# Kernel optimization log

Measured on AMD Instinct MI355X. Metric: run time of the kernel, lower is better.

The kernel has to match this reference:

```python
"""Interleaved hybrid decoder trunk: stick-breaking attention / chunked causal spatial-gating MLP,
each followed by a causal depthwise-conv gated FFN, DeepNorm post-LayerNorm residuals.

Inputs:  x (BATCH, SEQ, D_MODEL) float32 plus per-layer parameters (stacked by sub-layer type).
Output:  (BATCH, SEQ, D_MODEL).
Layer i uses token mixer (i mod 2): 0 = stick-breaking attention, 1 = chunked gMLP spatial gating.
"""
import jax, jax.numpy as jnp
from jax import lax

D_MODEL = 1024
BATCH = 32
SEQ = 2048
DEPTH = 4

N_MIXERS = 2
SB_HEADS = 16
SB_HEAD_DIM = D_MODEL // SB_HEADS
Q_BLOCK = 128
GMLP_WIDTH = 2 * D_MODEL
GMLP_GROUPS = 8
GMLP_CHUNK = 128
D_FF = ((8 * D_MODEL // 3 + 127) // 128) * 128
CONV_WIDTH = 3
LN_EPS = 1e-5
DEEPNORM_ALPHA = (2 * DEPTH) ** 0.25
DEEPNORM_BETA = (8 * DEPTH) ** -0.25
N_ATTN_LAYERS = (DEPTH + 1) // 2
N_GMLP_LAYERS = DEPTH // 2


def layer_norm(h, g, b):
    hf = h.astype(jnp.float32)
    mu = jnp.mean(hf, axis=-1, keepdims=True)
    var = jnp.mean(jnp.square(hf - mu), axis=-1, keepdims=True)
    y = (hf - mu) * lax.rsqrt(var + LN_EPS)
    return (y * g.astype(jnp.float32) + b.astype(jnp.float32)).astype(h.dtype)


def stick_breaking_attention(h, w_in, w_out):
    """h: (B,S,D). A[t,s] = beta_ts * prod_{s<j<t}(1-beta_tj), strictly causal, no positions."""
    B, S, _ = h.shape
    qkv = (h @ w_in).reshape(B, S, 3, SB_HEADS, SB_HEAD_DIM)
    q = jnp.transpose(qkv[:, :, 0], (0, 2, 1, 3))
    k = jnp.transpose(qkv[:, :, 1], (0, 2, 1, 3))
    v = jnp.transpose(qkv[:, :, 2], (0, 2, 1, 3))
    scale = SB_HEAD_DIM ** -0.5
    outs = []
    for blk in range(S // Q_BLOCK):
        q0 = blk * Q_BLOCK
        k_end = q0 + Q_BLOCK
        qb = q[:, :, q0:k_end]
        kb = k[:, :, :k_end]
        vb = v[:, :, :k_end]
        z = jnp.einsum('bhqd,bhkd->bhqk', qb, kb).astype(jnp.float32) * scale
        t_idx = q0 + jnp.arange(Q_BLOCK)[:, None]
        s_idx = jnp.arange(k_end)[None, :]
        causal = s_idx < t_idx
        log_beta = jax.nn.log_sigmoid(z)
        log_one_minus = jnp.where(causal, jax.nn.log_sigmoid(-z), 0.0)
        suffix = lax.cumsum(log_one_minus, axis=3, reverse=True) - log_one_minus
        a = jnp.where(causal, jnp.exp(log_beta + suffix), 0.0)
        outs.append(jnp.einsum('bhqk,bhkd->bhqd', a.astype(vb.dtype), vb))
    o = jnp.concatenate(outs, axis=2)
    o = jnp.transpose(o, (0, 2, 1, 3)).reshape(B, S, D_MODEL)
    return o @ w_out


def chunked_spatial_gating(h, w_in, ln_g, ln_b, w_s, b_s, w_out):
    """gMLP spatial gating within 128-position chunks, causal lower-triangular W_s per channel group."""
    B, S, _ = h.shape
    zz = jax.nn.gelu(h @ w_in)
    u, v = zz[..., :GMLP_WIDTH], zz[..., GMLP_WIDTH:]
    v = layer_norm(v, ln_g, ln_b)
    v = v.reshape(B, S // GMLP_CHUNK, GMLP_CHUNK, GMLP_GROUPS, GMLP_WIDTH // GMLP_GROUPS)
    tri = jnp.tril(jnp.ones((GMLP_CHUNK, GMLP_CHUNK), dtype=bool))
    w_causal = jnp.where(tri[None], w_s, 0.0).astype(v.dtype)
    s = jnp.einsum('gts,bnsgc->bntgc', w_causal, v)
    s = s + jnp.transpose(b_s, (1, 0))[None, None, :, :, None].astype(s.dtype)
    s = s.reshape(B, S, GMLP_WIDTH)
    return (u * s) @ w_out


def causal_depthwise_conv(a, w, b):
    """a: (B,S,C); w: (CONV_WIDTH,C); y[t] = sum_k w[k] * a[t-(CONV_WIDTH-1)+k] + b."""
    S = a.shape[1]
    pad = CONV_WIDTH - 1
    ap = jnp.pad(a, ((0, 0), (pad, 0), (0, 0)))
    y = b
    for tap in range(CONV_WIDTH):
        y = y + w[tap] * ap[:, tap:tap + S]
    return y


def conv_gated_ffn(h, w_up, conv_w, conv_b, w_down):
    a = h @ w_up
    a = causal_depthwise_conv(a, conv_w, conv_b)
    gate, val = a[..., :D_FF], a[..., D_FF:]
    return (jax.nn.silu(gate) * val) @ w_down


def setup_inputs(seed: int = 0) -> dict:
    key = jax.random.key(seed)
    ks = jax.random.split(key, 20)
    f32 = jnp.float32
    D, E, G, C, F = D_MODEL, GMLP_WIDTH, GMLP_GROUPS, GMLP_CHUNK, D_FF
    nrm = lambda k, shape, std: jax.random.normal(k, shape, f32) * std
    x = nrm(ks[0], (BATCH, SEQ, D), 1.0)
    attn_qk = nrm(ks[1], (N_ATTN_LAYERS, D, 2 * D), D ** -0.5)
    attn_v = nrm(ks[2], (N_ATTN_LAYERS, D, D), D ** -0.5 * DEEPNORM_BETA)
    attn_w_in = jnp.concatenate([attn_qk, attn_v], axis=-1)
    attn_w_out = nrm(ks[3], (N_ATTN_LAYERS, D, D), D ** -0.5 * DEEPNORM_BETA)
    gmlp_w_in = nrm(ks[4], (N_GMLP_LAYERS, D, 2 * E), D ** -0.5)
    gmlp_ln_g = 1.0 + nrm(ks[5], (N_GMLP_LAYERS, E), 0.02)
    gmlp_ln_b = nrm(ks[6], (N_GMLP_LAYERS, E), 0.02)
    gmlp_w_s = nrm(ks[7], (N_GMLP_LAYERS, G, C, C), C ** -0.5)
    gmlp_b_s = 1.0 + nrm(ks[8], (N_GMLP_LAYERS, G, C), 0.02)
    gmlp_w_out = nrm(ks[9], (N_GMLP_LAYERS, E, D), E ** -0.5 * DEEPNORM_BETA)
    ffn_w_up = nrm(ks[10], (DEPTH, D, 2 * F), D ** -0.5)
    ffn_conv_w = nrm(ks[11], (DEPTH, CONV_WIDTH, 2 * F), CONV_WIDTH ** -0.5)
    ffn_conv_b = nrm(ks[12], (DEPTH, 2 * F), 0.01)
    ffn_w_down = nrm(ks[13], (DEPTH, F, D), F ** -0.5 * DEEPNORM_BETA)
    ln_mix_g = 1.0 + nrm(ks[14], (DEPTH, D), 0.02)
    ln_mix_b = nrm(ks[15], (DEPTH, D), 0.02)
    ln_ffn_g = 1.0 + nrm(ks[16], (DEPTH, D), 0.02)
    ln_ffn_b = nrm(ks[17], (DEPTH, D), 0.02)
    return {"x": x, "attn_w_in": attn_w_in, "attn_w_out": attn_w_out,
            "gmlp_w_in": gmlp_w_in, "gmlp_ln_g": gmlp_ln_g, "gmlp_ln_b": gmlp_ln_b,
            "gmlp_w_s": gmlp_w_s, "gmlp_b_s": gmlp_b_s, "gmlp_w_out": gmlp_w_out,
            "ffn_w_up": ffn_w_up, "ffn_conv_w": ffn_conv_w, "ffn_conv_b": ffn_conv_b,
            "ffn_w_down": ffn_w_down, "ln_mix_g": ln_mix_g, "ln_mix_b": ln_mix_b,
            "ln_ffn_g": ln_ffn_g, "ln_ffn_b": ln_ffn_b}


def reference(x, attn_w_in, attn_w_out, gmlp_w_in, gmlp_ln_g, gmlp_ln_b, gmlp_w_s, gmlp_b_s,
              gmlp_w_out, ffn_w_up, ffn_conv_w, ffn_conv_b, ffn_w_down,
              ln_mix_g, ln_mix_b, ln_ffn_g, ln_ffn_b):
    h = x
    for i in range(DEPTH):
        j = i // N_MIXERS
        if i % N_MIXERS == 0:
            m = stick_breaking_attention(h, attn_w_in[j], attn_w_out[j])
        else:
            m = chunked_spatial_gating(h, gmlp_w_in[j], gmlp_ln_g[j], gmlp_ln_b[j],
                                       gmlp_w_s[j], gmlp_b_s[j], gmlp_w_out[j])
        h = layer_norm(DEEPNORM_ALPHA * h + m, ln_mix_g[i], ln_mix_b[i])
        f = conv_gated_ffn(h, ffn_w_up[i], ffn_conv_w[i], ffn_conv_b[i], ffn_w_down[i])
        h = layer_norm(DEEPNORM_ALPHA * h + f, ln_ffn_g[i], ln_ffn_b[i])
    return h
```

## Files before the change

kernel.hip:

```cpp
#include <hip/hip_runtime.h>
#include <hip/hip_cooperative_groups.h>
#include <cstdio>
#include <cstdint>
namespace cg = cooperative_groups;
__device__ __forceinline__ int opaque_tid() { int t = threadIdx.x; asm volatile("" : "+v"(t)); return t; }
namespace pg8 {
#define PG8_LAS __attribute__((address_space(3)))
typedef unsigned short bf16_t;
typedef short bf16x8 __attribute__((ext_vector_type(8)));
typedef float f32x4 __attribute__((ext_vector_type(4)));
typedef unsigned u32x4 __attribute__((ext_vector_type(4)));
constexpr int BM = 256, BK = 64, HALF = 128, HTB = HALF * BK * 2  , STAGE_BYTES = 8 * HTB, NXCD = 8, WGM = 8;

__host__ __device__ __forceinline__ int lds_byte(int r, int c) { const int st = (r >> 4) * 2 + (c >> 5), rr = r & 15, cc = c & 31, ob = rr * 64 + cc * 2; return st * 1024 + (ob ^ (((ob >> 9) & 1) << 5)); }
__host__ __device__ __forceinline__ void stage_rc(int b, int& R, int& C) { const int st = b / 1024, sb = b % 1024, swz = sb ^ (((sb >> 9) & 1) << 5); R = (st >> 1) * 16 + swz / 64; C = (st & 1) * 32 + (swz % 64) / 2; }
__host__ __device__ __forceinline__ int perm32(int rho) { const int n = rho >> 4, i = rho & 15; return 8 * (i >> 2) + 4 * n + (i & 3); }

struct Unit { int pm, pn; };
struct Gemm { const bf16_t* A; const bf16_t* Bt; int M, N, K; };

struct StaticOrder {
    int nM, nN, nwg, G, c, rev = 0;
    __host__ __device__ void init(int M, int N, int G_, int c_) { nM = M / BM; nN = N / BM; nwg = nM * nN; G = G_; c = c_; }
    __host__ __device__ bool next(int i, Unit& u) const {
        if ((long)i * G + c >= nwg) return false;
        const long L = (long)(rev ? (nwg / G - 1 - i) : i) * G + c;
        int wgid = (int)L; { const int q = nwg / NXCD, r = nwg % NXCD, xcd = wgid % NXCD, off = wgid / NXCD; wgid = (xcd < r ? xcd * (q + 1) : r * (q + 1) + (xcd - r) * q) + off; }
        const int nig = WGM * nN, gid = wgid / nig, fm = gid * WGM, gsz = (nM - fm) < WGM ? (nM - fm) : WGM;
        u.pm = fm + ((wgid % nig) % gsz); u.pn = (wgid % nig) / gsz; return true;
    }
    __device__ __forceinline__ void a_ready(const Unit&) const {}
    __device__ __forceinline__ void done(const Unit&) const {}
};
__device__ __forceinline__ unsigned cvt_pk_bf16(float lo, float hi) { unsigned r; asm volatile("v_cvt_pk_bf16_f32 %0, %1, %2" : "=v"(r) : "v"(lo), "v"(hi)); return r; }
typedef float f32x2 __attribute__((ext_vector_type(2)));
typedef unsigned u32x2e __attribute__((ext_vector_type(2)));
__device__ __forceinline__ float gelu_tanh(float x) {
    const float t = x * (-2.302208198f + (-0.1029432397f) * x * x);
    return x * __builtin_amdgcn_rcpf(1.0f + __builtin_amdgcn_exp2f(t));
}
struct EpiBf16 {
    static constexpr bool PERM = true, AFTER_DRAIN = false;
    bf16_t* O; int ldc; int act; int split_cols; size_t split_stride; float scale0;
    __device__ __forceinline__ void operator()(const f32x4 (&acc)[2][2][4][2], const Unit& u, int wr, int wc, int fr, int fq) const {
        const int row0 = u.pm * BM + wr * 64 + fr; int colt = u.pn * BM; bf16_t* base = O;
        float sc = 1.f; if (split_cols) { const int t = colt / split_cols; base += (size_t)t * split_stride; colt -= t * split_cols; if (t == 0) sc = scale0; }
        const int col0 = colt + wc * 32 + 8 * fq;
#pragma unroll
        for (int ai = 0; ai < 2; ++ai)
#pragma unroll
            for (int m = 0; m < 4; ++m) { bf16_t* rowp = base + (size_t)(row0 + ai * HALF + m * 16) * ldc + col0;
#pragma unroll
                for (int bj = 0; bj < 2; ++bj) { f32x4 v0 = acc[ai][bj][m][0], v1 = acc[ai][bj][m][1];
                    if (act) { v0 = (f32x4){gelu_tanh(v0[0]), gelu_tanh(v0[1]), gelu_tanh(v0[2]), gelu_tanh(v0[3])};
                               v1 = (f32x4){gelu_tanh(v1[0]), gelu_tanh(v1[1]), gelu_tanh(v1[2]), gelu_tanh(v1[3])}; }
                    v0 = v0 * sc; v1 = v1 * sc; u32x4 w; w.x = cvt_pk_bf16(v0[0], v0[1]); w.y = cvt_pk_bf16(v0[2], v0[3]); w.z = cvt_pk_bf16(v1[0], v1[1]); w.w = cvt_pk_bf16(v1[2], v1[3]);
                    *(u32x4*)(rowp + bj * HALF) = w; } }
    }
};
struct EpiRes {
    static constexpr bool PERM = false, AFTER_DRAIN = false;
    const float* base; float* out; int ldc; float alpha;
    __device__ __forceinline__ void operator()(const f32x4 (&acc)[2][2][4][2], const Unit& u, int wr, int wc, int fr, int fq) const {
        const int col0 = u.pn * BM + wc * 32 + 4 * fq;
#pragma unroll
        for (int ai = 0; ai < 2; ++ai)
#pragma unroll
            for (int m = 0; m < 4; ++m) { const size_t off = (size_t)(u.pm * BM + ai * HALF + wr * 64 + m * 16 + fr) * ldc + col0;
#pragma unroll
                for (int bj = 0; bj < 2; ++bj)
#pragma unroll
                    for (int n = 0; n < 2; ++n) { const f32x4 bs = *(const f32x4*)(base + off + bj * HALF + n * 16);
                        *(f32x4*)(out + off + bj * HALF + n * 16) = bs * alpha + acc[ai][bj][m][n]; }
                asm volatile("" ::: "memory"); }
    }
};

template <int CTRL> __device__ __forceinline__ float dpp_mov(float old, float src) {
    return __builtin_bit_cast(float, __builtin_amdgcn_update_dpp(__builtin_bit_cast(int, old), __builtin_bit_cast(int, src), CTRL, 0xf, 0xf, false));
}
struct SeqOrder {
    int G, c;
    __device__ bool next(int i, Unit& u) const { if (i >= 22) return false; int it, step;
        if (i < 16) { it = c + G * (i >> 3); step = i & 7; } else { const int v = 6 * c + (i - 16); it = 512 + (v >> 3); step = v & 7; }
        u.pn = it >> 5; u.pm = 8 * (it & 31) + step; return true; }
    __device__ __forceinline__ void a_ready(const Unit&) const {}
    __device__ __forceinline__ void done(const Unit&) const {}
};
struct EpiConv {
    static constexpr bool PERM = true, AFTER_DRAIN = false;
    bf16_t* O; const float* cw; const float* cb; PG8_LAS unsigned char* hl; int ldo, ncol2, nfeat; float* ht;
    __device__ __forceinline__ void operator()(const f32x4 (&acc)[2][2][4][2], const Unit& u, int wr, int wc, int fr, int fq) const {
        const int lcol = wc * 32 + 8 * fq;
        { const int t = opaque_tid();
          if (t < 256) { const int p = t >> 5, ch = t & 31, pp = p & 3; const float* src = (pp < 3 ? cw + pp * ncol2 : cb) + (p >> 2) * nfeat + 128 * u.pn + 4 * ch;
              *(PG8_LAS f32x4*)(hl + 10240 + (p * 128 + 4 * ch) * 4) = *(const f32x4*)src; } }
        float* const htu = ht + (size_t)(u.pm * 22 + u.pn) * 1024;
        if (fr >= 14) {
#pragma unroll
            for (int ai = 0; ai < 2; ++ai) { const int k = 2 * ai + wr;
                if (k < 3) { PG8_LAS unsigned char* hp = hl + k * 2048 + (fr - 14) * 1024 + lcol * 4;
#pragma unroll
                    for (int bj = 0; bj < 2; ++bj)
#pragma unroll
                        for (int n = 0; n < 2; ++n) *(PG8_LAS f32x4*)(hp + bj * 512 + n * 16) = acc[ai][bj][3][n]; }
                else {
#pragma unroll
                    for (int bj = 0; bj < 2; ++bj)
#pragma unroll
                        for (int n = 0; n < 2; ++n) *(f32x4*)(htu + (2 + fr - 14) * 256 + bj * 128 + lcol + 4 * n) = acc[ai][bj][3][n]; } }
        }
        if (wr == 0 && fr < 2) {
#pragma unroll
            for (int bj = 0; bj < 2; ++bj)
#pragma unroll
                for (int n = 0; n < 2; ++n) *(f32x4*)(htu + fr * 256 + bj * 128 + lcol + 4 * n) = acc[0][bj][0][n];
        }
        asm volatile("s_waitcnt lgkmcnt(0)" ::: "memory"); __builtin_amdgcn_s_barrier(); asm volatile("" ::: "memory");
#pragma unroll
        for (int n = 0; n < 2; ++n) {
            const int f = 128 * u.pn + lcol + 4 * n;
            PG8_LAS const float* const wl = (PG8_LAS const float*)(hl + 10240) + lcol + 4 * n;
            const f32x4 wg0 = *(PG8_LAS const f32x4*)(wl), wg1 = *(PG8_LAS const f32x4*)(wl + 128), wg2 = *(PG8_LAS const f32x4*)(wl + 256), bg = *(PG8_LAS const f32x4*)(wl + 384);
            const f32x4 wv0 = *(PG8_LAS const f32x4*)(wl + 512), wv1 = *(PG8_LAS const f32x4*)(wl + 640), wv2 = *(PG8_LAS const f32x4*)(wl + 768), bv = *(PG8_LAS const f32x4*)(wl + 896);
#pragma unroll
            for (int ai = 0; ai < 2; ++ai) {
                const int k = 2 * ai + wr;
                const int rslot = k > 0 ? k - 1 : 0;
                PG8_LAS const unsigned char* hp = hl + rslot * 2048 + (lcol + 4 * n) * 4;
                f32x4 hg2 = *(PG8_LAS const f32x4*)hp, hv2 = *(PG8_LAS const f32x4*)(hp + 512), hg1 = *(PG8_LAS const f32x4*)(hp + 1024), hv1 = *(PG8_LAS const f32x4*)(hp + 1536);
                if (k == 0) { hg2 = (f32x4){0.f, 0.f, 0.f, 0.f}; hv2 = hg2; hg1 = hg2; hv1 = hg2; }
#pragma unroll
                for (int m = 0; m < 4; ++m) {
                    float r[4];
#pragma unroll
                    for (int e = 0; e < 4; ++e) {
                        const float xg = acc[ai][0][m][n][e], xv = acc[ai][1][m][n][e];
                        float o1g, o2g, o1v, o2v;
                        if (m == 0) { o1g = hg1[e]; o2g = fr == 0 ? hg2[e] : hg1[e]; o1v = hv1[e]; o2v = fr == 0 ? hv2[e] : hv1[e]; }
                        else { const float pgv = acc[ai][0][m > 0 ? m - 1 : 0][n][e], pvv = acc[ai][1][m > 0 ? m - 1 : 0][n][e];
// ... 142 lines not shown
        const char* nA = has_next ? (const char*)g.A + (size_t)nxt.pm * tstep : cA; const char* nB = has_next ? (const char*)g.Bt + (size_t)nxt.pn * tstep : cB;
        for (int t = 0; t < nt; t += 2) {
            const bool last = (t == nt - 2);
            const char* a1 = cA + (size_t)(t + 1) * kstep;
            const char* a2 = last ? nA : cA + (size_t)(t + 2) * kstep; const char* b2 = last ? nB : cB + (size_t)(t + 2) * kstep;
            const char* a3 = a2 + kstep; const char* b3 = b2 + kstep;
            if (last && has_next) S.a_ready(nxt);
            if constexpr (SP2) {
            PG8_LDB(B0, 0, 0); PG8_LDB(B1, 0, 1); PG8_SCHED; PG8_LDA(At, 0, 0); PG8_STAGE(PG8_SA(1, 1), a1 + hstep, voffA);
            PG8_WAIT_V(8); PG8_WAIT_L(0); PG8_BAR; PG8_MMA(0, 0, At, B0); PG8_MMA(0, 1, At, B1); PG8_BAR; PG8_SCHED;
            PG8_LDA(At, 0, 1); PG8_STAGE(PG8_SB(0, 0), b2, voffB); PG8_STAGE(PG8_SB(0, 1), b2 + hstep, voffB); PG8_STAGE(PG8_SA(0, 0), a2, voffA);
            PG8_WAIT_V(8); PG8_WAIT_L(0); PG8_BAR; PG8_MMA(1, 0, At, B0); PG8_MMA(1, 1, At, B1); PG8_BAR; PG8_SCHED;
            PG8_LDB(B0, 1, 0); PG8_LDB(B1, 1, 1); PG8_SCHED; PG8_LDA(At, 1, 0); PG8_STAGE(PG8_SA(0, 1), a2 + hstep, voffA);
            PG8_WAIT_V(8); PG8_WAIT_L(0); PG8_BAR; PG8_MMA(0, 0, At, B0); PG8_MMA(0, 1, At, B1); PG8_BAR; PG8_SCHED;
            PG8_LDA(At, 1, 1); PG8_STAGE(PG8_SB(1, 0), b3, voffB); PG8_STAGE(PG8_SB(1, 1), b3 + hstep, voffB); PG8_STAGE(PG8_SA(1, 0), a3, voffA);
            PG8_WAIT_V(8); PG8_WAIT_L(0); PG8_BAR; PG8_MMA(1, 0, At, B0); PG8_MMA(1, 1, At, B1); PG8_BAR; PG8_SCHED;
            } else {
            PG8_LDB(B0, 0, 0); PG8_SCHED; PG8_LDA(At, 0, 0); PG8_STAGE(PG8_SA(1, 1), a1 + hstep, voffA);
            PG8_WAIT_L(8); PG8_BAR; PG8_WAIT_L(0); PG8_MMA(0, 0, At, B0); PG8_BAR; PG8_SCHED;
            PG8_LDB(B1, 0, 1); PG8_STAGE(PG8_SB(0, 0), b2, voffB);
            PG8_BAR; PG8_WAIT_L(0); PG8_MMA(0, 1, At, B1); PG8_BAR;
            PG8_LDA(At, 0, 1); PG8_STAGE(PG8_SA(0, 0), a2, voffA);
            PG8_BAR; PG8_WAIT_L(0); PG8_MMA(1, 0, At, B0); PG8_BAR; PG8_SCHED;
            PG8_STAGE(PG8_SB(0, 1), b2 + hstep, voffB);
            PG8_WAIT_V(6); PG8_BAR; PG8_MMA(1, 1, At, B1); PG8_BAR;
            PG8_LDB(B0, 1, 0); PG8_SCHED; PG8_LDA(At, 1, 0); PG8_STAGE(PG8_SA(0, 1), a2 + hstep, voffA);
            PG8_WAIT_L(8); PG8_BAR; PG8_WAIT_L(0); PG8_MMA(0, 0, At, B0); PG8_BAR; PG8_SCHED;
            PG8_LDB(B1, 1, 1); PG8_STAGE(PG8_SB(1, 0), b3, voffB);
            PG8_BAR; PG8_WAIT_L(0); PG8_MMA(0, 1, At, B1); PG8_BAR;
            PG8_LDA(At, 1, 1); PG8_STAGE(PG8_SA(1, 0), a3, voffA);
            PG8_BAR; PG8_WAIT_L(0); PG8_MMA(1, 0, At, B0); PG8_BAR; PG8_SCHED;
            PG8_STAGE(PG8_SB(1, 1), b3 + hstep, voffB);
            PG8_WAIT_V(6); PG8_BAR; PG8_MMA(1, 1, At, B1); PG8_BAR;
            }
        }
        if constexpr (ALIGN_EPI) { if (wr == 0) PG8_BAR; }
        if constexpr (!Epi::AFTER_DRAIN) { E(acc, cur, wr, wc, fr, fq); S.done(cur); }
        if (!has_next) break;
#pragma unroll
        for (int a = 0; a < 2; ++a)
#pragma unroll
            for (int b = 0; b < 2; ++b)
#pragma unroll
                for (int m = 0; m < 4; ++m)
#pragma unroll
                    for (int n = 0; n < 2; ++n) acc[a][b][m][n] = (f32x4){0.f, 0.f, 0.f, 0.f};
        cur = nxt; cA = nA; cB = nB; ++ui;
        if constexpr (ALIGN_EPI) { if (wr == 1) PG8_BAR; }
    }
    PG8_WAIT_V(0);
    if constexpr (!ALIGN_EPI) { if (wr == 0) PG8_BAR; }
    PG8_BAR;
    if constexpr (Epi::AFTER_DRAIN) { E.fused(acc, cur, wr, wc, fr, fq, lds, wid, lane); S.done(cur); }
#undef PG8_SA
#undef PG8_SB
#undef PG8_STAGE
#undef PG8_LDA
#undef PG8_LDB
#undef PG8_MMA
#undef PG8_WAIT_V
#undef PG8_WAIT_L
#undef PG8_BAR
#undef PG8_SCHED
}
}

constexpr int NB = 32, SEQ = 2048, DM = 1024, NTOK = NB * SEQ;
constexpr int NH = 16, HD = 64, GW = 2048, GG = 8, GC = 128, FF = 2816, FF2 = 5632, DEPTH = 4;
constexpr float LN_EPS = 1e-5f;
constexpr float DN_ALPHA = 1.681792830507429f;
constexpr int HALF_TOK = NTOK / 2;

constexpr size_t MiB = 1u << 20;
constexpr size_t WS_ATTN_IN = 0, WS_ATTN_OUT = 12 * MiB, WS_GMLP_IN = 16 * MiB, WS_GMLP_OUT = 32 * MiB, WS_FFN_UP = 40 * MiB, WS_FFN_DOWN = 84 * MiB, WS_WS = 106 * MiB;
constexpr size_t WS_MS = 110 * MiB;
constexpr size_t WS_CTL = 107 * MiB;
constexpr size_t WS_ST = 108 * MiB;
constexpr size_t WS_HB = 112 * MiB;
constexpr size_t WS_R = 240 * MiB;
constexpr size_t WS_Q = WS_R, WS_K = WS_R + 128 * MiB, WS_V = WS_R + 256 * MiB, WS_O = WS_R + 384 * MiB;
constexpr size_t WS_ZZ = WS_R, WS_GT = WS_R + 512 * MiB;
constexpr size_t WS_HT = WS_R + 400 * MiB;
constexpr size_t WS_G = WS_R;
constexpr size_t WS_END = 1008 * MiB;

constexpr int LDS_BYTES = 147456;

#define LAS __attribute__((address_space(3)))
typedef unsigned short bf16;
typedef unsigned u32x4 __attribute__((ext_vector_type(4)));
typedef unsigned u32x2 __attribute__((ext_vector_type(2)));
typedef float f32x4 __attribute__((ext_vector_type(4)));
typedef float f32x16 __attribute__((ext_vector_type(16)));
typedef short bf16x8 __attribute__((ext_vector_type(8)));
typedef short s16x4 __attribute__((ext_vector_type(4)));

__device__ __forceinline__ unsigned pk2(float lo, float hi) { return pg8::cvt_pk_bf16(lo, hi); }
__device__ __forceinline__ float bflo(unsigned w) { return __uint_as_float(w << 16); }
__device__ __forceinline__ float bfhi(unsigned w) { return __uint_as_float(w & 0xffff0000u); }
__device__ __forceinline__ float wave_sum(float v) {
#pragma unroll
    for (int o = 1; o < 64; o <<= 1) v += __shfl_xor(v, o);
    return v;
}
__device__ __forceinline__ s16x4 vtr(LAS const unsigned char* p) { return __builtin_bit_cast(s16x4, __builtin_amdgcn_ds_read_tr16_b64_v4i16((LAS s16x4*)p)); }

__device__ __forceinline__ void transpose_item(const float* W, int K, int N, bf16* WT, int perm, LAS float* scr, int item, int lane) {
    const int nblk = N / 32, kb = item / nblk, nb = item % nblk, k0 = 64 * kb, n0 = 32 * nb;
    int r0 = n0;
    if (perm) { const int bj = n0 / FF, f0 = n0 - bj * FF; r0 = (f0 >> 7) * 256 + bj * 128 + (f0 & 127); }
#pragma unroll 8
    for (int i = 0; i < 32; ++i) { const int kk = 2 * i + (lane >> 5); scr[kk * 33 + (lane & 31)] = W[(size_t)(k0 + kk) * N + n0 + (lane & 31)]; }
    asm volatile("s_waitcnt lgkmcnt(0)" ::: "memory");
    const int c = lane & 7;
#pragma unroll
    for (int j = 0; j < 4; ++j) { const int n = (lane >> 3) + 8 * j; const LAS float* s = scr + (8 * c) * 33 + n;
        u32x4 o; o.x = pk2(s[0 * 33], s[1 * 33]); o.y = pk2(s[2 * 33], s[3 * 33]); o.z = pk2(s[4 * 33], s[5 * 33]); o.w = pk2(s[6 * 33], s[7 * 33]);
        *(u32x4*)(WT + (size_t)(r0 + n) * K + k0 + 8 * c) = o; }
    asm volatile("s_waitcnt lgkmcnt(0)" ::: "memory");
}

struct Args { const float* in[17]; float* out; unsigned char* ws; };

__device__ __forceinline__ void ln_apply(const float* Y, float* Yo, bf16* HB, const float* st, float* ms, const float* gam, const float* bet, int gw, int ngw, int lane) {
    f32x4 g4[4], b4[4];
#pragma unroll
    for (int j = 0; j < 4; ++j) { g4[j] = ((const f32x4*)gam)[lane + 64 * j]; b4[j] = ((const f32x4*)bet)[lane + 64 * j]; }
    for (int m = gw; m < NTOK; m += ngw) {
        const f32x4* yr = (const f32x4*)(Y + (size_t)m * DM) + lane;
        f32x4 v[4];
#pragma unroll
        for (int j = 0; j < 4; ++j) v[j] = yr[64 * j];
        const f32x4 a = *(const f32x4*)(st + (size_t)m * 8), b = *(const f32x4*)(st + (size_t)m * 8 + 4);
        const float s = (a[0] + a[2]) + (b[0] + b[2]), q = (a[1] + a[3]) + (b[1] + b[3]);
        const float mean = s * (1.f / DM), rstd = 1.f / sqrtf(q * (1.f / DM) - mean * mean + LN_EPS);
        if (lane == 0) { ms[(size_t)m * 2] = mean; ms[(size_t)m * 2 + 1] = rstd; }
        u32x2* o8 = (u32x2*)(HB + (size_t)m * DM) + lane;
#pragma unroll
        for (int j = 0; j < 4; ++j) { const f32x4 o = (v[j] - mean) * rstd * g4[j] + b4[j]; if (Yo) ((f32x4*)(Yo + (size_t)m * DM) + lane)[64 * j] = o; u32x2 w; w.x = pk2(o.x, o.y); w.y = pk2(o.z, o.w); o8[64 * j] = w; }
    }
}

__device__ __forceinline__ void ffn_fix_phase(const float* HT, bf16* Gb, const float* cw, const float* cb, int cu, int G, int tid) {
    const int sub = tid >> 6, r = (tid >> 5) & 1, f = (tid & 31) * 4;
    for (int up = cu * 8 + sub; up < 224 * 22; up += G * 8) {
        const int pn = up % 22, pq = up / 22, pm = pq + pq / 7 + 1;
        const float* hc = HT + (size_t)(pm * 22 + pn) * 1024; const float* hp = HT + (size_t)((pm - 1) * 22 + pn) * 1024;
        f32x4 y[2];
#pragma unroll
        for (int hh = 0; hh < 2; ++hh) { const int c = hh * 128 + f; const int F = hh * FF + 128 * pn + f;
            const f32x4 h0 = *(const f32x4*)(hc + c), h1 = *(const f32x4*)(hc + 256 + c), t0 = *(const f32x4*)(hp + 512 + c), t1 = *(const f32x4*)(hp + 768 + c);
            const f32x4 x0 = r ? h1 : h0, xm1 = r ? h0 : t1, xm2 = r ? t1 : t0;
            y[hh] = *(const f32x4*)(cb + F) + *(const f32x4*)(cw + F) * xm2 + *(const f32x4*)(cw + FF2 + F) * xm1 + *(const f32x4*)(cw + 2 * FF2 + F) * x0; }
        float v[4];
#pragma unroll
        for (int e = 0; e < 4; ++e) v[e] = y[0][e] * __builtin_amdgcn_rcpf(1.0f + __builtin_amdgcn_exp2f(-1.4426950408889634f * y[0][e])) * y[1][e];
        u32x2 w; w.x = pk2(v[0], v[1]); w.y = pk2(v[2], v[3]);
        *(u32x2*)(Gb + (size_t)(pm * 256 + r) * FF + 128 * pn + f) = w;
    }
}

__device__ __forceinline__ void attn_phase(LAS unsigned char* lds, const bf16* Q, const bf16* K, const bf16* V, bf16* O, int cu, int G, int rev) {
    const int tid = opaque_tid(), lane = tid & 63, wid = __builtin_amdgcn_readfirstlane(tid >> 6), q32 = lane & 31, hi = lane >> 5, li = lane & 15;
    LAS unsigned char* Ks = lds + wid * 10752;
    LAS unsigned char* Vs = Ks + 4608;
    const int lkey = lane >> 3, lch = lane & 7;
    const float LOG2E = 1.4426950408889634f;
    for (int k = 0; k < 16; ++k) {
        const int idx = cu * 8 + wid + 2048 * (k & 3), b = 4 * (idx & 7) + (rev ? 3 - (k >> 2) : (k >> 2)), h = (idx >> 3) & 15, qb = idx >> 7;
        const size_t rowbase = (size_t)b * SEQ;
        const int q0w = qb * 32;
        bf16x8 qf[4];
        { const bf16* qp = Q + (rowbase + q0w + q32) * DM + h * HD + hi * 8;
#pragma unroll
          for (int ks = 0; ks < 4; ++ks) qf[ks] = *(const bf16x8*)(qp + ks * 16); }
        f32x16 o0, o1;
#pragma unroll
        for (int r = 0; r < 16; ++r) { o0[r] = 0.f; o1[r] = 0.f; }
        float R = 0.f;
        const bf16* kp = K + (rowbase + lkey) * DM + h * HD + lch * 8;
        const bf16* vp = V + (rowbase + lkey) * DM + h * HD + lch * 8;
        u32x4 kr[4], vr[4];
#pragma unroll
        for (int jj = 0; jj < 4; ++jj) { kr[jj] = *(const u32x4*)(kp + (size_t)(q0w + 8 * jj) * DM); vr[jj] = *(const u32x4*)(vp + (size_t)(q0w + 8 * jj) * DM); }
        for (int key0 = q0w; key0 >= 0; key0 -= 32) {
#pragma unroll
            for (int jj = 0; jj < 4; ++jj) { *(LAS u32x4*)(Ks + (lkey + 8 * jj) * 144 + lch * 16) = kr[jj]; *(LAS u32x4*)(Vs + (lkey + 8 * jj) * 192 + lch * 16) = vr[jj]; }
            asm volatile("s_waitcnt lgkmcnt(0)" ::: "memory");
            if (key0 >= 32) {
#pragma unroll
                for (int jj = 0; jj < 4; ++jj) { kr[jj] = *(const u32x4*)(kp + (size_t)(key0 - 32 + 8 * jj) * DM); vr[jj] = *(const u32x4*)(vp + (size_t)(key0 - 32 + 8 * jj) * DM); } }
            const bool diag = (key0 == q0w);
            f32x16 s;
#pragma unroll
            for (int r = 0; r < 16; ++r) s[r] = 0.f;
#pragma unroll
            for (int ks = 0; ks < 4; ++ks) { const bf16x8 kf = *(LAS const bf16x8*)(Ks + q32 * 144 + (16 * ks + 8 * hi) * 2);
                s = __builtin_amdgcn_mfma_f32_32x32x16_bf16(kf, qf[ks], s, 0, 0, 0); }
            float zs[16], l1[16];
#pragma unroll
            for (int r = 0; r < 16; ++r) { const float z = s[r] * LOG2E; const float e = __builtin_amdgcn_exp2f(-__builtin_fabsf(z)); const float t = __builtin_amdgcn_logf(1.0f + e);
                float l = -(__builtin_fmaxf(z, 0.f) + t);
                if (diag) { const int kl = 8 * (r >> 2) + 4 * hi + (r & 3); if (kl >= q32) l = 0.f; }
                zs[r] = z; l1[r] = l; }
            float G0[4], G1[4];
#pragma unroll
            for (int j = 0; j < 4; ++j) { const float gs = (l1[4 * j] + l1[4 * j + 1]) + (l1[4 * j + 2] + l1[4 * j + 3]);
                auto rr = __builtin_amdgcn_permlane32_swap(__float_as_uint(gs), __float_as_uint(gs), false, false); G0[j] = __uint_as_float(rr[0]); G1[j] = __uint_as_float(rr[1]); }
            float p[16]; float run = R;
#pragma unroll
            for (int j = 3; j >= 0; --j) { float sfx = run + (hi == 0 ? G1[j] : 0.f);
#pragma unroll
                for (int e = 3; e >= 0; --e) { const int r = 4 * j + e; float val = __builtin_amdgcn_exp2f(l1[r] + zs[r] + sfx);
                    if (diag) { const int kl = 8 * j + 4 * hi + e; if (kl >= q32) val = 0.f; }
                    p[r] = val; sfx += l1[r]; }
                run += G0[j] + G1[j]; }
            R = run;
#pragma unroll
            for (int ks2 = 0; ks2 < 2; ++ks2) {
                u32x4 pw; pw.x = pk2(p[8 * ks2], p[8 * ks2 + 1]); pw.y = pk2(p[8 * ks2 + 2], p[8 * ks2 + 3]); pw.z = pk2(p[8 * ks2 + 4], p[8 * ks2 + 5]); pw.w = pk2(p[8 * ks2 + 6], p[8 * ks2 + 7]);
                const bf16x8 pb = __builtin_bit_cast(bf16x8, pw);
#pragma unroll
                for (int dh = 0; dh < 2; ++dh) {
                    LAS const unsigned char* va = Vs + (16 * ks2 + 4 * hi + (li >> 2)) * 192 + (32 * dh + 16 * ((lane >> 4) & 1) + 4 * (li & 3)) * 2;
                    const s16x4 lo = vtr(va), hi4 = vtr(va + 8 * 192);
                    const bf16x8 vf = (bf16x8){lo[0], lo[1], lo[2], lo[3], hi4[0], hi4[1], hi4[2], hi4[3]};
                    if (dh == 0) o0 = __builtin_amdgcn_mfma_f32_32x32x16_bf16(vf, pb, o0, 0, 0, 0);
                    else         o1 = __builtin_amdgcn_mfma_f32_32x32x16_bf16(vf, pb, o1, 0, 0, 0);
                }
            }
            asm volatile("s_waitcnt lgkmcnt(0)" ::: "memory");
            if (__all(R < -150.0f)) break;
        }
        bf16* op = O + (rowbase + q0w + q32) * DM + h * HD + 4 * hi;
#pragma unroll
        for (int j = 0; j < 4; ++j) { u32x2 w0, w1; w0.x = pk2(o0[4 * j], o0[4 * j + 1]); w0.y = pk2(o0[4 * j + 2], o0[4 * j + 3]); w1.x = pk2(o1[4 * j], o1[4 * j + 1]); w1.y = pk2(o1[4 * j + 2], o1[4 * j + 3]);
            *(u32x2*)(op + 8 * j) = w0; *(u32x2*)(op + 32 + 8 * j) = w1; }
    }
    __syncthreads();
}

__device__ __forceinline__ void spatial_phase(LAS unsigned char* lds, const bf16* ZZ, bf16* GT, const bf16* Wc, const float* bs, const float* gam, const float* bet, int cu, int G, int rev) {
    const int tid = opaque_tid(), lane = tid & 63, wid = __builtin_amdgcn_readfirstlane(tid >> 6), fr = lane & 15, kg = lane >> 4;
    LAS float* st = (LAS float*)(lds + 69632);
    const int wr = wid >> 2, wc = wid & 3;
    for (int k = 0; k < 2; ++k) {
        const int cls = 2 * k + (cu >> 7); const int chunk = 64 * (cu & 7) + 16 * (rev ? 3 - cls : cls) + ((cu >> 3) & 15);
        const size_t row0 = (size_t)chunk * GC;
        __syncthreads();
        for (int i0 = 0; i0 < 16; i0 += 4) {
            u32x4 w[4][4]; float s[4], mean[4], s2[4];
#pragma unroll
            for (int rr = 0; rr < 4; ++rr) { const bf16* vr = ZZ + (row0 + 16 * wid + i0 + rr) * 4096 + GW;
#pragma unroll
                for (int j = 0; j < 4; ++j) w[rr][j] = *(const u32x4*)(vr + (lane + 64 * j) * 8); }
#pragma unroll
            for (int rr = 0; rr < 4; ++rr) { float a = 0.f;
#pragma unroll
                for (int j = 0; j < 4; ++j)
#pragma unroll
                    for (int e = 0; e < 4; ++e) a += bflo(w[rr][j][e]) + bfhi(w[rr][j][e]);
                s[rr] = a; }
#pragma unroll
            for (int rr = 0; rr < 4; ++rr) mean[rr] = wave_sum(s[rr]) * (1.f / GW);
#pragma unroll
            for (int rr = 0; rr < 4; ++rr) { float a = 0.f;
#pragma unroll
                for (int j = 0; j < 4; ++j)
#pragma unroll
                    for (int e = 0; e < 4; ++e) { const float d0 = bflo(w[rr][j][e]) - mean[rr], d1 = bfhi(w[rr][j][e]) - mean[rr]; a += d0 * d0 + d1 * d1; }
                s2[rr] = a; }
#pragma unroll
            for (int rr = 0; rr < 4; ++rr) { const float rstd = 1.f / sqrtf(wave_sum(s2[rr]) * (1.f / GW) + LN_EPS); const int r = 16 * wid + i0 + rr;
                if (lane == 0) { st[2 * r] = mean[rr]; st[2 * r + 1] = rstd; } }
        }
        const int c8 = tid & 31, srow = tid >> 5;
        LAS unsigned char* const wl = lds + 72704;
        const int wt = tid >> 2, wq = tid & 3;
        u32x4 nv[8], nw[4];
#pragma unroll
        for (int it = 0; it < 8; ++it) nv[it] = *(const u32x4*)(ZZ + (row0 + it * 16 + srow) * 4096 + GW + c8 * 8);
#pragma unroll
        for (int q = 0; q < 4; ++q) nw[q] = *(const u32x4*)(Wc + (size_t)wt * GC + wq * 32 + q * 8);
        for (int g = 0; g < GG; ++g) {
            __syncthreads();
            { const float* gp = gam + g * 256 + c8 * 8; const float* bp = bet + g * 256 + c8 * 8;
              const f32x4 ga = *(const f32x4*)gp, gb = *(const f32x4*)(gp + 4), ba = *(const f32x4*)bp, bb = *(const f32x4*)(bp + 4);
#pragma unroll
              for (int q = 0; q < 4; ++q) *(LAS u32x4*)(wl + wt * 272 + wq * 64 + q * 16) = nw[q];
#pragma unroll
              for (int it = 0; it < 8; ++it) { const int s = it * 16 + srow;
                  const u32x4 w = nv[it];
                  const float mean = st[2 * s], rstd = st[2 * s + 1];
                  u32x4 o;
                  o.x = pk2((bflo(w.x) - mean) * rstd * ga.x + ba.x, (bfhi(w.x) - mean) * rstd * ga.y + ba.y);
                  o.y = pk2((bflo(w.y) - mean) * rstd * ga.z + ba.z, (bfhi(w.y) - mean) * rstd * ga.w + ba.w);
                  o.z = pk2((bflo(w.z) - mean) * rstd * gb.x + bb.x, (bfhi(w.z) - mean) * rstd * gb.y + bb.y);
                  o.w = pk2((bflo(w.w) - mean) * rstd * gb.z + bb.z, (bfhi(w.w) - mean) * rstd * gb.w + bb.w);
                  *(LAS u32x4*)(lds + s * 544 + c8 * 16) = o; } }
            __syncthreads();
            if (g + 1 < GG) {
#pragma unroll
                for (int it = 0; it < 8; ++it) nv[it] = *(const u32x4*)(ZZ + (row0 + it * 16 + srow) * 4096 + GW + (g + 1) * 256 + c8 * 8);
#pragma unroll
                for (int q = 0; q < 4; ++q) nw[q] = *(const u32x4*)(Wc + (size_t)(g + 1) * GC * GC + (size_t)wt * GC + wq * 32 + q * 8); }
            u32x2 uu[4][4];
#pragma unroll
            for (int tb = 0; tb < 4; ++tb)
#pragma unroll
                for (int cb = 0; cb < 4; ++cb) uu[tb][cb] = *(const u32x2*)(ZZ + (row0 + 64 * wr + 16 * tb + fr) * 4096 + g * 256 + 64 * wc + 16 * cb + 4 * kg);
            f32x4 acc[4][4];
#pragma unroll
            for (int a = 0; a < 4; ++a)
#pragma unroll
                for (int b2 = 0; b2 < 4; ++b2) acc[a][b2] = (f32x4){0.f, 0.f, 0.f, 0.f};
#pragma unroll
            for (int ks = 0; ks < 4; ++ks) {
                if (32 * ks <= 64 * wr + 63) {
                    bf16x8 X[4], Y[4];
#pragma unroll
                    for (int tb = 0; tb < 4; ++tb) { LAS const unsigned char* wp = wl + (64 * wr + 16 * tb + fr) * 272 + (32 * ks + 4 * kg) * 2;
                        const u32x2 a = *(LAS const u32x2*)wp, b2 = *(LAS const u32x2*)(wp + 32); const u32x4 w = (u32x4){a.x, a.y, b2.x, b2.y}; Y[tb] = __builtin_bit_cast(bf16x8, w); }
#pragma unroll
                    for (int cb = 0; cb < 4; ++cb) { LAS const unsigned char* xa = lds + (32 * ks + 4 * kg + (fr >> 2)) * 544 + (64 * wc + 16 * cb + 4 * (fr & 3)) * 2;
                        const s16x4 lo = vtr(xa), hi4 = vtr(xa + 16 * 544);
                        X[cb] = (bf16x8){lo[0], lo[1], lo[2], lo[3], hi4[0], hi4[1], hi4[2], hi4[3]}; }
#pragma unroll
                    for (int tb = 0; tb < 4; ++tb)
#pragma unroll
                        for (int cb = 0; cb < 4; ++cb) acc[tb][cb] = __builtin_amdgcn_mfma_f32_16x16x32_bf16(X[cb], Y[tb], acc[tb][cb], 0, 0, 0);
                }
            }
#pragma unroll
            for (int tb = 0; tb < 4; ++tb) { const int t = 64 * wr + 16 * tb + fr; const float bsv = bs[g * GC + t];
#pragma unroll
                for (int cb = 0; cb < 4; ++cb) { const int c = g * 256 + 64 * wc + 16 * cb + 4 * kg;
                    const u32x2 u = uu[tb][cb];
                    u32x2 o; o.x = pk2(bflo(u.x) * (acc[tb][cb][0] + bsv), bfhi(u.x) * (acc[tb][cb][1] + bsv)); o.y = pk2(bflo(u.y) * (acc[tb][cb][2] + bsv), bfhi(u.y) * (acc[tb][cb][3] + bsv));
                    *(u32x2*)(GT + (row0 + t) * GW + c) = o; } }
        }
    }
}

#ifndef PROBE
#define PROBE 0
#endif
#ifndef G2_REV
#define G2_REV 1
#endif
__device__ __forceinline__ void gbar(unsigned* ctr, unsigned target) {
    asm volatile("s_waitcnt vmcnt(0)" ::: "memory");
    __syncthreads();
    if (threadIdx.x == 0) {
        __builtin_amdgcn_fence(__ATOMIC_RELEASE, "agent");
        asm volatile("s_waitcnt vmcnt(0)" ::: "memory");
        __hip_atomic_fetch_add(ctr, 1u, __ATOMIC_RELAXED, __HIP_MEMORY_SCOPE_AGENT);
        while (__hip_atomic_load(ctr, __ATOMIC_RELAXED, __HIP_MEMORY_SCOPE_AGENT) < target) __builtin_amdgcn_s_sleep(1);
        __builtin_amdgcn_fence(__ATOMIC_ACQUIRE, "agent");
        asm volatile("s_waitcnt vmcnt(0)" ::: "memory");
    }
    __syncthreads();
}
#define GSYNC() do { bar_target += (unsigned)G; gbar(bar_ctr, bar_target); if (PROBE == 7) { bar_target += (unsigned)G; gbar(bar_ctr, bar_target); } } while (0)
__global__ void __launch_bounds__(512, 2) fwd_kernel(Args args) {
    extern __shared__ __attribute__((aligned(16))) unsigned char lds_raw[];
    cg::grid_group grid = cg::this_grid();
    LAS unsigned char* lds = (LAS unsigned char*)lds_raw;
    const int G = gridDim.x, cu = blockIdx.x, ngw = G * 8;
    unsigned char* ws = args.ws;
    const float* x = args.in[0];
    float* out = args.out;
    bf16* HB = (bf16*)(ws + WS_HB);
    unsigned* bar_ctr = (unsigned*)(ws + WS_CTL); unsigned bar_target = 0u;
    if (cu == 0 && threadIdx.x < 8) __hip_atomic_store((unsigned*)(ws + WS_CTL + 8192) + 64 * threadIdx.x, 0u, __ATOMIC_RELAXED, __HIP_MEMORY_SCOPE_AGENT);
    if (cu == 0 && threadIdx.x == 0) __hip_atomic_store(bar_ctr, 0u, __ATOMIC_RELAXED, __HIP_MEMORY_SCOPE_AGENT);

    for (int rep = 0; rep < (PROBE == 8 ? 2 : 1); ++rep) {
        const int tid = opaque_tid(), lane = tid & 63, wave = __builtin_amdgcn_readfirstlane(tid >> 6), gw = cu * 8 + wave;
        LAS float* scr = (LAS float*)(lds + wave * 16384);
        for (int mat = 0; mat < 16; ++mat) {
            const float* W; bf16* WT; int K, N, perm = 0;
            if (mat < 2)       { W = args.in[1] + (size_t)mat * DM * 3072;        WT = (bf16*)(ws + WS_ATTN_IN) + (size_t)mat * 3072 * DM;        K = DM; N = 3072; }
            else if (mat < 4)  { W = args.in[2] + (size_t)(mat - 2) * DM * DM;    WT = (bf16*)(ws + WS_ATTN_OUT) + (size_t)(mat - 2) * DM * DM;   K = DM; N = DM; }
            else if (mat < 6)  { W = args.in[3] + (size_t)(mat - 4) * DM * 4096;  WT = (bf16*)(ws + WS_GMLP_IN) + (size_t)(mat - 4) * 4096 * DM;  K = DM; N = 4096; }
            else if (mat < 8)  { W = args.in[8] + (size_t)(mat - 6) * GW * DM;    WT = (bf16*)(ws + WS_GMLP_OUT) + (size_t)(mat - 6) * DM * GW;   K = GW; N = DM; }
            else if (mat < 12) { W = args.in[9] + (size_t)(mat - 8) * DM * FF2;   WT = (bf16*)(ws + WS_FFN_UP) + (size_t)(mat - 8) * FF2 * DM;    K = DM; N = FF2; perm = 1; }
            else               { W = args.in[12] + (size_t)(mat - 12) * FF * DM;  WT = (bf16*)(ws + WS_FFN_DOWN) + (size_t)(mat - 12) * DM * FF;  K = FF; N = DM; }
            const int nitems = (K / 64) * (N / 32);
            for (int it = gw; it < nitems; it += ngw) transpose_item(W, K, N, WT, perm, scr, it, lane);
        }
        { const float* wsrc = args.in[6]; bf16* wd = (bf16*)(ws + WS_WS);
          for (int i = cu * 512 + tid; i < 2 * GG * GC * GC; i += G * 512) { const int s = i & 127, t = (i >> 7) & 127; const float v = (s <= t) ? wsrc[i] : 0.f; wd[i] = (bf16)(pk2(v, v) & 0xffffu); } }
        for (int m = gw; m < NTOK; m += ngw) {
            const f32x4* xr = (const f32x4*)(x + (size_t)m * DM) + lane; u32x2* o8 = (u32x2*)(HB + (size_t)m * DM) + lane;
#pragma unroll
            for (int j = 0; j < 4; ++j) { const f32x4 v = xr[64 * j]; u32x2 w; w.x = pk2(v.x, v.y); w.y = pk2(v.z, v.w); o8[64 * j] = w;
                typedef _Float16 h16x2 __attribute__((ext_vector_type(2))); const h16x2 ha = {(_Float16)v.x, (_Float16)v.y}, hc = {(_Float16)v.z, (_Float16)v.w};
                u32x2 w2; w2.x = __builtin_bit_cast(unsigned, ha); w2.y = __builtin_bit_cast(unsigned, hc); ((u32x2*)((unsigned short*)out + (size_t)m * DM) + lane)[64 * j] = w2; }
        }
    }
    grid.sync();

    int dir = 0;
    for (int layer = 0; layer < DEPTH; ++layer) {
        const int j = layer >> 1, mixer = layer & 1;
        for (int step = 0; step < 2; ++step) {
            if (step == 0) {
                pg8::Gemm g; pg8::EpiBf16 E;
                if (mixer == 0) { g = pg8::Gemm{HB, (const bf16*)(ws + WS_ATTN_IN) + (size_t)j * 3072 * DM, NTOK, 3072, DM};
                    E = pg8::EpiBf16{(bf16*)(ws + WS_Q), DM, 0, DM, (size_t)NTOK * DM, 0.125f}; }
                else { g = pg8::Gemm{HB, (const bf16*)(ws + WS_GMLP_IN) + (size_t)j * 4096 * DM, NTOK, 4096, DM};
                    E = pg8::EpiBf16{(bf16*)(ws + WS_ZZ), 4096, 1, 0, 0, 1.f}; }
                pg8::StaticOrder S; S.rev = dir; dir ^= 1; S.init(g.M, g.N, G, cu);
                for (int rep = 0; rep < (PROBE == 1 ? 2 : 1); ++rep)
                pg8::gemm_phase<pg8::EpiBf16, pg8::StaticOrder, true, true>(lds, g, S, E);
            } else {
                pg8::Gemm g{HB, (const bf16*)(ws + WS_FFN_UP) + (size_t)layer * FF2 * DM, NTOK, FF2, DM};
                pg8::EpiConv E{(bf16*)(ws + WS_G), args.in[10] + (size_t)layer * 3 * FF2, args.in[11] + (size_t)layer * FF2, lds + 131072, FF, FF2, FF, (float*)(ws + WS_HT)};
                pg8::StaticOrder S; S.rev = dir; dir ^= 1; S.init(g.M, g.N, G, cu);
                for (int rep = 0; rep < (PROBE == 4 ? 2 : 1); ++rep)
                pg8::gemm_phase<pg8::EpiConv, pg8::StaticOrder, true, true>(lds, g, S, E);
                GSYNC();
                ffn_fix_phase((const float*)(ws + WS_HT), (bf16*)(ws + WS_G), args.in[10] + (size_t)layer * 3 * FF2, args.in[11] + (size_t)layer * FF2, cu, G, opaque_tid());
            }
            GSYNC();
            if (step == 0) {
                for (int rep = 0; rep < (((PROBE == 2 && mixer == 0) || (PROBE == 3 && mixer == 1)) ? 2 : 1); ++rep)
                if (mixer == 0) attn_phase(lds, (const bf16*)(ws + WS_Q), (const bf16*)(ws + WS_K), (const bf16*)(ws + WS_V), (bf16*)(ws + WS_O), cu, G, dir);
                else spatial_phase(lds, (const bf16*)(ws + WS_ZZ), (bf16*)(ws + WS_GT), (const bf16*)(ws + WS_WS) + (size_t)j * GG * GC * GC, args.in[7] + j * GG * GC, args.in[4] + j * GW, args.in[5] + j * GW, cu, G, dir); dir ^= 1;
                GSYNC();
            }
            const int lnidx = 2 * layer + step;
            {
                pg8::Gemm g;
                if (step == 0 && mixer == 0) g = pg8::Gemm{(const bf16*)(ws + WS_O), (const bf16*)(ws + WS_ATTN_OUT) + (size_t)j * DM * DM, NTOK, DM, DM};
                else if (step == 0) g = pg8::Gemm{(const bf16*)(ws + WS_GT), (const bf16*)(ws + WS_GMLP_OUT) + (size_t)j * DM * GW, NTOK, DM, GW};
                else g = pg8::Gemm{(const bf16*)(ws + WS_G), (const bf16*)(ws + WS_FFN_DOWN) + (size_t)layer * DM * FF, NTOK, DM, FF};
                const int pl = (lnidx - 1) >> 1;
                const float* pgam = lnidx == 0 ? nullptr : (((lnidx - 1) & 1) ? args.in[15] : args.in[13]) + pl * DM;
                const float* pbet = lnidx == 0 ? nullptr : (((lnidx - 1) & 1) ? args.in[16] : args.in[14]) + pl * DM;
                const float* cgam = (step == 0 ? args.in[13] : args.in[15]) + layer * DM;
                const float* cbet = (step == 0 ? args.in[14] : args.in[16]) + layer * DM;
                const bool lastln = lnidx == 2 * DEPTH - 1;
                pg8::EpiResLn E{lastln ? (const unsigned short*)HB : (const unsigned short*)out, lastln ? 1 : 0, out, (float*)(ws + WS_ST), cgam, cbet, HB, (unsigned short*)out,
                                (unsigned*)(ws + WS_CTL + 8192), 128u * (unsigned)lnidx, lastln ? 1 : 0, lds + 131072, dir};
                pg8::StaticOrder S; S.rev = dir; dir ^= 1; S.init(g.M, g.N, G, cu);
                if (PROBE == 9) { pg8::EpiBf16 E0{(bf16*)(ws + WS_R + (step == 1 ? 512 * MiB : 0)), DM, 0, 0, 0, 1.f};
                    pg8::gemm_phase<pg8::EpiBf16, pg8::StaticOrder, true, true>(lds, g, S, E0); }
                pg8::gemm_phase<pg8::EpiResLn, pg8::StaticOrder, true, true>(lds, g, S, E);
            }
            if (lnidx != 2 * DEPTH - 1) GSYNC();
        }
    }
}

extern "C" void kernel_launch(void* const* d_in, const int* in_sizes, int n_in, void* d_out, int out_size, void* d_ws, size_t ws_size, hipStream_t stream) {
    static int grid = 0;
    if (grid == 0) {
        if (n_in != 17 || out_size != NTOK * DM || ws_size < WS_END) { fprintf(stderr, "kernel_launch: unexpected shapes (n_in %d, out %d, ws %zu)\n", n_in, out_size, ws_size); grid = -1; return; }
        int dev = 0, cus = 0, per_cu = 0;
        hipGetDevice(&dev);
        hipDeviceGetAttribute(&cus, hipDeviceAttributeMultiprocessorCount, dev);
        if (hipFuncSetAttribute((const void*)fwd_kernel, hipFuncAttributeMaxDynamicSharedMemorySize, LDS_BYTES) != hipSuccess) { fprintf(stderr, "kernel_launch: hipFuncSetAttribute failed\n"); grid = -1; return; }
        if (hipOccupancyMaxActiveBlocksPerMultiprocessor(&per_cu, (const void*)fwd_kernel, 512, LDS_BYTES) != hipSuccess || per_cu < 1) { fprintf(stderr, "kernel_launch: occupancy query says %d\n", per_cu); per_cu = 1; }
        (void)hipGetLastError();
        grid = cus * per_cu;
        fprintf(stderr, "kernel_launch: grid %d (cus %d x %d)\n", grid, cus, per_cu);
        if (grid != 256) { fprintf(stderr, "kernel_launch: the fused LayerNorm epilogue's group barrier is laid out for a 256-workgroup grid; nothing launched\n"); grid = -1; return; }
    }
    if (grid < 0) return;
    Args a{};
    for (int i = 0; i < 17; ++i) a.in[i] = (const float*)d_in[i];
    a.out = (float*)d_out; a.ws = (unsigned char*)d_ws;
    void* kargs[] = {&a};
    hipError_t e = hipLaunchCooperativeKernel((const void*)fwd_kernel, dim3(grid), dim3(512), kargs, LDS_BYTES, stream);
    if (e != hipSuccess) fprintf(stderr, "cooperative launch failed: %s (grid %d)\n", hipGetErrorString(e), grid);
}
```

Before: 9.118 ms.

## Fuse gMLP gate LayerNorm statistics into the input GEMM epilogue

The gMLP input GEMM epilogue now accumulates per-row sum and sum of squares of the gate half (columns at or above 2048) after GELU. It reduces them across lanes and through LDS, then writes per-tile partials to a new workspace buffer. The spatial phase reads these partials instead of re-reading 2048 bf16 values per row to compute mean and variance in two passes. This removes a full read of the gate tensor. In exchange it adds an extra barrier and reduction to half of the GEMM tiles, and the single-pass variance (E[x²]−mean²) is computed from fp32 values before bf16 rounding, which risks small numeric differences.

Result: no change. 9.072 ms, median of 2 (-0.5%).

```diff
diff --git a/kernel.hip b/kernel.hip
--- a/kernel.hip
+++ b/kernel.hip
@@ -42,20 +42,33 @@
 struct EpiBf16 {
     static constexpr bool PERM = true, AFTER_DRAIN = false;
     bf16_t* O; int ldc; int act; int split_cols; size_t split_stride; float scale0;
+    float* vst; PG8_LAS float* sl;
     __device__ __forceinline__ void operator()(const f32x4 (&acc)[2][2][4][2], const Unit& u, int wr, int wc, int fr, int fq) const {
         const int row0 = u.pm * BM + wr * 64 + fr; int colt = u.pn * BM; bf16_t* base = O;
         float sc = 1.f; if (split_cols) { const int t = colt / split_cols; base += (size_t)t * split_stride; colt -= t * split_cols; if (t == 0) sc = scale0; }
         const int col0 = colt + wc * 32 + 8 * fq;
+        const bool dost = vst != nullptr && u.pn >= 8;
 #pragma unroll
         for (int ai = 0; ai < 2; ++ai)
 #pragma unroll
-            for (int m = 0; m < 4; ++m) { bf16_t* rowp = base + (size_t)(row0 + ai * HALF + m * 16) * ldc + col0;
+            for (int m = 0; m < 4; ++m) { bf16_t* rowp = base + (size_t)(row0 + ai * HALF + m * 16) * ldc + col0; float rs = 0.f, rq = 0.f;
 #pragma unroll
                 for (int bj = 0; bj < 2; ++bj) { f32x4 v0 = acc[ai][bj][m][0], v1 = acc[ai][bj][m][1];
                     if (act) { v0 = (f32x4){gelu_tanh(v0[0]), gelu_tanh(v0[1]), gelu_tanh(v0[2]), gelu_tanh(v0[3])};
                                v1 = (f32x4){gelu_tanh(v1[0]), gelu_tanh(v1[1]), gelu_tanh(v1[2]), gelu_tanh(v1[3])}; }
+                    if (dost) { rs += ((v0[0] + v0[1]) + (v0[2] + v0[3])) + ((v1[0] + v1[1]) + (v1[2] + v1[3]));
+                                rq += ((v0[0] * v0[0] + v0[1] * v0[1]) + (v0[2] * v0[2] + v0[3] * v0[3])) + ((v1[0] * v1[0] + v1[1] * v1[1]) + (v1[2] * v1[2] + v1[3] * v1[3])); }
                     v0 = v0 * sc; v1 = v1 * sc; u32x4 w; w.x = cvt_pk_bf16(v0[0], v0[1]); w.y = cvt_pk_bf16(v0[2], v0[3]); w.z = cvt_pk_bf16(v1[0], v1[1]); w.w = cvt_pk_bf16(v1[2], v1[3]);
-                    *(u32x4*)(rowp + bj * HALF) = w; } }
+                    *(u32x4*)(rowp + bj * HALF) = w; }
+                if (dost) { rs += __shfl_xor(rs, 16); rs += __shfl_xor(rs, 32); rq += __shfl_xor(rq, 16); rq += __shfl_xor(rq, 32);
+                    const int lrow = ai * HALF + wr * 64 + m * 16 + fr; if (fq == 0) { sl[(lrow * 4 + wc) * 2] = rs; sl[(lrow * 4 + wc) * 2 + 1] = rq; } } }
+        if (dost) {
+            asm volatile("s_waitcnt lgkmcnt(0)" ::: "memory"); __builtin_amdgcn_s_barrier(); asm volatile("" ::: "memory");
+            const int t = opaque_tid();
+            if (t < 256) { const f32x4 a = *(PG8_LAS const f32x4*)(sl + t * 8), b = *(PG8_LAS const f32x4*)(sl + t * 8 + 4);
+                typedef float f32x2v __attribute__((ext_vector_type(2)));
+                *(f32x2v*)(vst + ((size_t)u.pm * BM + t) * 16 + (u.pn - 8) * 2) = (f32x2v){(a[0] + a[2]) + (b[0] + b[2]), (a[1] + a[3]) + (b[1] + b[3])}; }
+        }
     }
 };
 struct EpiRes {
@@ -364,7 +377,8 @@
 constexpr size_t WS_ZZ = WS_R, WS_GT = WS_R + 512 * MiB;
 constexpr size_t WS_HT = WS_R + 400 * MiB;
 constexpr size_t WS_G = WS_R;
-constexpr size_t WS_END = 1008 * MiB;
+constexpr size_t WS_VST = 1008 * MiB;
+constexpr size_t WS_END = 1012 * MiB;
 
 constexpr int LDS_BYTES = 147456;
 
@@ -522,7 +536,7 @@
     __syncthreads();
 }
 
-__device__ __forceinline__ void spatial_phase(LAS unsigned char* lds, const bf16* ZZ, bf16* GT, const bf16* Wc, const float* bs, const float* gam, const float* bet, int cu, int G, int rev) {
+__device__ __forceinline__ void spatial_phase(LAS unsigned char* lds, const bf16* ZZ, bf16* GT, const bf16* Wc, const float* bs, const float* gam, const float* bet, const float* VST, int cu, int G, int rev) {
     const int tid = opaque_tid(), lane = tid & 63, wid = __builtin_amdgcn_readfirstlane(tid >> 6), fr = lane & 15, kg = lane >> 4;
     LAS float* st = (LAS float*)(lds + 69632);
     const int wr = wid >> 2, wc = wid & 3;
@@ -530,32 +544,11 @@
         const int cls = 2 * k + (cu >> 7); const int chunk = 64 * (cu & 7) + 16 * (rev ? 3 - cls : cls) + ((cu >> 3) & 15);
         const size_t row0 = (size_t)chunk * GC;
         __syncthreads();
-        for (int i0 = 0; i0 < 16; i0 += 4) {
-            u32x4 w[4][4]; float s[4], mean[4], s2[4];
-#pragma unroll
-            for (int rr = 0; rr < 4; ++rr) { const bf16* vr = ZZ + (row0 + 16 * wid + i0 + rr) * 4096 + GW;
-#pragma unroll
-                for (int j = 0; j < 4; ++j) w[rr][j] = *(const u32x4*)(vr + (lane + 64 * j) * 8); }
-#pragma unroll
-            for (int rr = 0; rr < 4; ++rr) { float a = 0.f;
-#pragma unroll
-                for (int j = 0; j < 4; ++j)
-#pragma unroll
-                    for (int e = 0; e < 4; ++e) a += bflo(w[rr][j][e]) + bfhi(w[rr][j][e]);
-                s[rr] = a; }
-#pragma unroll
-            for (int rr = 0; rr < 4; ++rr) mean[rr] = wave_sum(s[rr]) * (1.f / GW);
-#pragma unroll
-            for (int rr = 0; rr < 4; ++rr) { float a = 0.f;
-#pragma unroll
-                for (int j = 0; j < 4; ++j)
-#pragma unroll
-                    for (int e = 0; e < 4; ++e) { const float d0 = bflo(w[rr][j][e]) - mean[rr], d1 = bfhi(w[rr][j][e]) - mean[rr]; a += d0 * d0 + d1 * d1; }
-                s2[rr] = a; }
-#pragma unroll
-            for (int rr = 0; rr < 4; ++rr) { const float rstd = 1.f / sqrtf(wave_sum(s2[rr]) * (1.f / GW) + LN_EPS); const int r = 16 * wid + i0 + rr;
-                if (lane == 0) { st[2 * r] = mean[rr]; st[2 * r + 1] = rstd; } }
-        }
+        { const int row = tid >> 2, part = tid & 3;
+          const f32x4 a = *(const f32x4*)(VST + (row0 + row) * 16 + part * 4);
+          float sm = a[0] + a[2], sq = a[1] + a[3];
+          sm += __shfl_xor(sm, 1); sm += __shfl_xor(sm, 2); sq += __shfl_xor(sq, 1); sq += __shfl_xor(sq, 2);
+          if (part == 0) { const float mean = sm * (1.f / GW); st[2 * row] = mean; st[2 * row + 1] = 1.f / sqrtf(sq * (1.f / GW) - mean * mean + LN_EPS); } }
         const int c8 = tid & 31, srow = tid >> 5;
         LAS unsigned char* const wl = lds + 72704;
         const int wt = tid >> 2, wq = tid & 3;
@@ -690,9 +683,9 @@
             if (step == 0) {
                 pg8::Gemm g; pg8::EpiBf16 E;
                 if (mixer == 0) { g = pg8::Gemm{HB, (const bf16*)(ws + WS_ATTN_IN) + (size_t)j * 3072 * DM, NTOK, 3072, DM};
-                    E = pg8::EpiBf16{(bf16*)(ws + WS_Q), DM, 0, DM, (size_t)NTOK * DM, 0.125f}; }
+                    E = pg8::EpiBf16{(bf16*)(ws + WS_Q), DM, 0, DM, (size_t)NTOK * DM, 0.125f, nullptr, nullptr}; }
                 else { g = pg8::Gemm{HB, (const bf16*)(ws + WS_GMLP_IN) + (size_t)j * 4096 * DM, NTOK, 4096, DM};
-                    E = pg8::EpiBf16{(bf16*)(ws + WS_ZZ), 4096, 1, 0, 0, 1.f}; }
+                    E = pg8::EpiBf16{(bf16*)(ws + WS_ZZ), 4096, 1, 0, 0, 1.f, (float*)(ws + WS_VST), (LAS float*)(lds + 131072)}; }
                 pg8::StaticOrder S; S.rev = dir; dir ^= 1; S.init(g.M, g.N, G, cu);
                 for (int rep = 0; rep < (PROBE == 1 ? 2 : 1); ++rep)
                 pg8::gemm_phase<pg8::EpiBf16, pg8::StaticOrder, true, true>(lds, g, S, E);
@@ -709,7 +702,7 @@
             if (step == 0) {
                 for (int rep = 0; rep < (((PROBE == 2 && mixer == 0) || (PROBE == 3 && mixer == 1)) ? 2 : 1); ++rep)
                 if (mixer == 0) attn_phase(lds, (const bf16*)(ws + WS_Q), (const bf16*)(ws + WS_K), (const bf16*)(ws + WS_V), (bf16*)(ws + WS_O), cu, G, dir);
-                else spatial_phase(lds, (const bf16*)(ws + WS_ZZ), (bf16*)(ws + WS_GT), (const bf16*)(ws + WS_WS) + (size_t)j * GG * GC * GC, args.in[7] + j * GG * GC, args.in[4] + j * GW, args.in[5] + j * GW, cu, G, dir); dir ^= 1;
+                else spatial_phase(lds, (const bf16*)(ws + WS_ZZ), (bf16*)(ws + WS_GT), (const bf16*)(ws + WS_WS) + (size_t)j * GG * GC * GC, args.in[7] + j * GG * GC, args.in[4] + j * GW, args.in[5] + j * GW, (const float*)(ws + WS_VST), cu, G, dir); dir ^= 1;
                 GSYNC();
             }
             const int lnidx = 2 * layer + step;
```
